# Performance work log

Hardware: AMD Instinct MI355X
Metric: run time of the kernel (lower is better)

The kernel has to match this reference:

```python
"""Hybrid macaron decoder layer with parallel gated token mixers and adaLN conditioning.

Inputs:
  x: (BATCH, SEQ, D_MODEL) residual stream
  c: (BATCH, D_MODEL) per-sequence conditioning vector
  per-layer parameters stacked along a leading DEPTH axis; final RMSNorm gain (D_MODEL,)
Output:
  (BATCH, SEQ, D_MODEL)

Per layer:
  x += 1/2 * gate1 * SwiGLU(adaLN1(RMSNorm(x)))
  x += gate2 * Mixer(adaLN2(RMSNorm(x)))
      Mixer: one combined input projection -> [stick-breaking attention heads | RG-LRU channel groups | merge gates]
             each branch projected to D_MODEL, merged by per-channel sigmoid gates, one output projection
  x += 1/2 * gate3 * SwiGLU(adaLN3(RMSNorm(x)))
then a final RMSNorm.
"""
import jax, jax.numpy as jnp
from jax import lax
import numpy as np

D_MODEL = 2048
BATCH = 4
SEQ = 4096
DEPTH = 1

N_ATTN_HEADS = 8
ATTN_HEAD_DIM = 128
ATTN_WIDTH = N_ATTN_HEADS * ATTN_HEAD_DIM
Q_BLOCK = 128
LRU_WIDTH = D_MODEL // 2
LRU_BLOCKS = 8
LRU_BLOCK = LRU_WIDTH // LRU_BLOCKS
CONV_WIDTH = 4
LRU_C = 8.0
D_FF = ((8 * D_MODEL // 3 + 255) // 256) * 256
N_MOD = 9
EPS = 1e-6

IN_WIDTHS = (ATTN_WIDTH, ATTN_WIDTH, ATTN_WIDTH, LRU_WIDTH, LRU_WIDTH, D_MODEL, D_MODEL)
IN_TOTAL = sum(IN_WIDTHS)
IN_SPLITS = tuple(int(s) for s in np.cumsum(IN_WIDTHS)[:-1])


def rms_norm(x, g):
    xf = x.astype(jnp.float32)
    y = xf * lax.rsqrt(jnp.mean(xf * xf, axis=-1, keepdims=True) + EPS)
    return (y * g.astype(jnp.float32)).astype(x.dtype)


def modulate(x, shift, scale):
    return x * (1.0 + scale[:, None, :]) + shift[:, None, :]


def swiglu(x, w_in, w_out):
    gate, up = jnp.split(x @ w_in, 2, axis=-1)
    return (jax.nn.silu(gate) * up) @ w_out


def causal_depthwise_conv(x, w, b):
    y = lax.conv_general_dilated(
        x, w[:, None, :].astype(x.dtype), window_strides=(1,),
        padding=[(CONV_WIDTH - 1, 0)],
        dimension_numbers=("NWC", "WIO", "NWC"),
        feature_group_count=x.shape[-1])
    return y + b


def stick_breaking_attention(q, k, v):
    """q, k, v: (B, H, S, Dh). o_t = sum_{s<t} beta_ts prod_{s<j<t}(1-beta_tj) v_s."""
    S = q.shape[2]
    scale = ATTN_HEAD_DIM ** -0.5
    outs = []
    for blk in range(S // Q_BLOCK):
        q0 = blk * Q_BLOCK
        n_keys = q0 + Q_BLOCK
        qb = q[:, :, q0:n_keys]
        kb = k[:, :, :n_keys]
        vb = v[:, :, :n_keys]
        z = jnp.einsum("bhqd,bhkd->bhqk", qb, kb).astype(jnp.float32) * scale
        t_idx = q0 + jnp.arange(Q_BLOCK)[:, None]
        s_idx = jnp.arange(n_keys)[None, :]
        before = s_idx < t_idx
        log_keep = jnp.where(before, jax.nn.log_sigmoid(-z), 0.0)
        rev = lax.cumsum(log_keep, axis=3, reverse=True)
        between = jnp.concatenate([rev[..., 1:], jnp.zeros_like(rev[..., :1])], axis=-1)
        w = jnp.where(before, jnp.exp(jax.nn.log_sigmoid(z) + between), 0.0)
        outs.append(jnp.einsum("bhqk,bhkd->bhqd", w.astype(vb.dtype), vb))
    return jnp.concatenate(outs, axis=2)


def rg_lru(x, w_r, b_r, w_i, b_i, lam):
    """x: (B, S, C). h_t = a_t h_{t-1} + sqrt(1-a_t^2) (i_t x_t), a_t = sigmoid(lam)^(c r_t)."""
    B, S, C = x.shape
    xb = x.reshape(B, S, LRU_BLOCKS, LRU_BLOCK)
    r = jax.nn.sigmoid(jnp.einsum("bsnc,ncd->bsnd", xb, w_r).reshape(B, S, C) + b_r)
    i = jax.nn.sigmoid(jnp.einsum("bsnc,ncd->bsnd", xb, w_i).reshape(B, S, C) + b_i)
    log_a = -LRU_C * r.astype(jnp.float32) * jax.nn.softplus(-lam.astype(jnp.float32))
    a = jnp.exp(log_a)
    u = jnp.sqrt(-jnp.expm1(2.0 * log_a)) * (i * x).astype(jnp.float32)

    def combine(left, right):
        a_l, b_l = left
        a_r, b_r2 = right
        return a_l * a_r, a_r * b_l + b_r2

    _, h = lax.associative_scan(combine, (a, u), axis=1)
    return h.astype(x.dtype)


def hybrid_mixer(h, w_in, conv_w, conv_b, w_r, b_r, w_i, b_i, lam, w_br_attn, w_br_lru, w_out):
    B, S, _ = h.shape
    q, k, v, xr, gr, g_attn, g_lru = jnp.split(h @ w_in, IN_SPLITS, axis=-1)

    def heads(t):
        return t.reshape(B, S, N_ATTN_HEADS, ATTN_HEAD_DIM).transpose(0, 2, 1, 3)

    y_attn = stick_breaking_attention(heads(q), heads(k), heads(v))
    y_attn = y_attn.transpose(0, 2, 1, 3).reshape(B, S, ATTN_WIDTH)

    xr = causal_depthwise_conv(xr, conv_w, conv_b)
    y_lru = rg_lru(xr, w_r, b_r, w_i, b_i, lam) * jax.nn.gelu(gr)

    merged = (jax.nn.sigmoid(g_attn) * (y_attn @ w_br_attn)
              + jax.nn.sigmoid(g_lru) * (y_lru @ w_br_lru))
    return merged @ w_out


def setup_inputs(seed: int = 0) -> dict:
    key = jax.random.key(seed)
    ks = jax.random.split(key, 24)
    f32 = jnp.float32

    def nrm(k, shape, std):
        return jax.random.normal(k, shape, f32) * std

    u = jax.random.uniform(ks[13], (DEPTH, LRU_WIDTH), f32, 0.9, 0.999)
    a0 = u ** (1.0 / LRU_C)
    lam = jnp.log(a0) - jnp.log1p(-a0)

    return {
        "x": nrm(ks[0], (BATCH, SEQ, D_MODEL), 1.0),
        "c": nrm(ks[1], (BATCH, D_MODEL), 1.0),
        "w_ada": nrm(ks[2], (DEPTH, D_MODEL, N_MOD * D_MODEL), 0.5 * D_MODEL ** -0.5),
        "b_ada": nrm(ks[3], (DEPTH, N_MOD * D_MODEL), 0.01),
        "norm_ffn1": 1.0 + nrm(ks[4], (DEPTH, D_MODEL), 0.01),
        "w_ffn1_in": nrm(ks[5], (DEPTH, D_MODEL, 2 * D_FF), D_MODEL ** -0.5),
        "w_ffn1_out": nrm(ks[6], (DEPTH, D_FF, D_MODEL), D_FF ** -0.5),
        "norm_mix": 1.0 + nrm(ks[7], (DEPTH, D_MODEL), 0.01),
        "w_in": nrm(ks[8], (DEPTH, D_MODEL, IN_TOTAL), D_MODEL ** -0.5),
        "conv_w": nrm(ks[9], (DEPTH, CONV_WIDTH, LRU_WIDTH), CONV_WIDTH ** -0.5),
        "conv_b": nrm(ks[10], (DEPTH, LRU_WIDTH), 0.01),
        "w_rg_gate": nrm(ks[11], (DEPTH, LRU_BLOCKS, LRU_BLOCK, LRU_BLOCK), LRU_BLOCK ** -0.5),
        "b_rg_gate": nrm(ks[12], (DEPTH, LRU_WIDTH), 0.01),
        "w_in_gate": nrm(ks[14], (DEPTH, LRU_BLOCKS, LRU_BLOCK, LRU_BLOCK), LRU_BLOCK ** -0.5),
        "b_in_gate": nrm(ks[15], (DEPTH, LRU_WIDTH), 0.01),
        "lru_lambda": lam,
        "w_branch_attn": nrm(ks[16], (DEPTH, ATTN_WIDTH, D_MODEL), ATTN_WIDTH ** -0.5),
        "w_branch_lru": nrm(ks[17], (DEPTH, LRU_WIDTH, D_MODEL), LRU_WIDTH ** -0.5),
        "w_out": nrm(ks[18], (DEPTH, D_MODEL, D_MODEL), D_MODEL ** -0.5),
        "norm_ffn2": 1.0 + nrm(ks[19], (DEPTH, D_MODEL), 0.01),
        "w_ffn2_in": nrm(ks[20], (DEPTH, D_MODEL, 2 * D_FF), D_MODEL ** -0.5),
        "w_ffn2_out": nrm(ks[21], (DEPTH, D_FF, D_MODEL), D_FF ** -0.5),
        "norm_final": 1.0 + nrm(ks[22], (D_MODEL,), 0.01),
    }


def reference(x, c, w_ada, b_ada, norm_ffn1, w_ffn1_in, w_ffn1_out, norm_mix, w_in,
              conv_w, conv_b, w_rg_gate, b_rg_gate, w_in_gate, b_in_gate, lru_lambda,
              w_branch_attn, w_branch_lru, w_out, norm_ffn2, w_ffn2_in, w_ffn2_out,
              norm_final):
    h = x
    c_act = jax.nn.silu(c)
    for l in range(DEPTH):
        mod = c_act @ w_ada[l] + b_ada[l]
        sh1, sc1, g1, sh2, sc2, g2, sh3, sc3, g3 = jnp.split(mod, N_MOD, axis=-1)

        y = modulate(rms_norm(h, norm_ffn1[l]), sh1, sc1)
        h = h + 0.5 * g1[:, None, :] * swiglu(y, w_ffn1_in[l], w_ffn1_out[l])

        y = modulate(rms_norm(h, norm_mix[l]), sh2, sc2)
        h = h + g2[:, None, :] * hybrid_mixer(
            y, w_in[l], conv_w[l], conv_b[l], w_rg_gate[l], b_rg_gate[l],
            w_in_gate[l], b_in_gate[l], lru_lambda[l],
            w_branch_attn[l], w_branch_lru[l], w_out[l])

        y = modulate(rms_norm(h, norm_ffn2[l]), sh3, sc3)
        h = h + 0.5 * g3[:, None, :] * swiglu(y, w_ffn2_in[l], w_ffn2_out[l])
    return rms_norm(h, norm_final)
```

## Files before the change

### kernel.hip

```cpp
#include <hip/hip_runtime.h>
#include <hip/hip_cooperative_groups.h>
#include <cstdio>
#include <cstdint>
namespace cg = cooperative_groups;

#define DI __device__ __forceinline__
#define LAS __attribute__((address_space(3)))

constexpr int T = 16384, D = 2048, DFF = 5632, SEQ = 4096;
constexpr int NMOD = 9 * D;
constexpr int PW = 8192;
constexpr float EPS = 1e-6f;
constexpr float LOG2E = 1.4426950408889634f;
constexpr float QSCALE = 0.08838834764831845f * 1.4426950408889634f;
constexpr int LDS_BYTES = 131072;

constexpr size_t WS_MOD   = 4096;
constexpr size_t WS_LSUM  = WS_MOD + (size_t)4 * NMOD * 4;
constexpr size_t WS_W1IN  = WS_LSUM + (size_t)256 * 1024 * 8;
constexpr size_t WS_W1OUT = WS_W1IN + (size_t)2 * DFF * D * 2;
constexpr size_t WS_W2IN  = WS_W1OUT + (size_t)D * DFF * 2;
constexpr size_t WS_W2OUT = WS_W2IN + (size_t)2 * DFF * D * 2;
constexpr size_t WS_WINM  = WS_W2OUT + (size_t)D * DFF * 2;
constexpr size_t WS_WV    = WS_WINM + (size_t)8192 * D * 2;
constexpr size_t WS_WBR   = WS_WV + (size_t)1024 * D * 2;
constexpr size_t WS_WO    = WS_WBR + (size_t)D * D * 2;
constexpr size_t WS_WG    = WS_WO + (size_t)D * D * 2;
constexpr size_t WS_Y     = WS_WG + (size_t)2 * 8 * 128 * 128 * 2;
constexpr size_t WS_P     = WS_Y + (size_t)T * D * 2;
constexpr size_t WS_VT    = WS_P + (size_t)T * PW * 2;
constexpr size_t WS_YM    = WS_VT + (size_t)1024 * T * 2;
constexpr size_t WS_END   = WS_YM + (size_t)T * D * 2;

typedef unsigned short bf16_t;
typedef short bf16x8 __attribute__((ext_vector_type(8)));
typedef float f32x4 __attribute__((ext_vector_type(4)));
typedef float f32x16 __attribute__((ext_vector_type(16)));
typedef float f32x2v __attribute__((ext_vector_type(2)));
typedef __bf16 bf16x2v __attribute__((ext_vector_type(2)));
typedef unsigned u32x4 __attribute__((ext_vector_type(4)));
typedef unsigned u32x2 __attribute__((ext_vector_type(2)));

DI unsigned pk_bf16(float lo, float hi) { f32x2v f = {lo, hi}; bf16x2v b = __builtin_convertvector(f, bf16x2v); return __builtin_bit_cast(unsigned, b); }
DI bf16_t to_bf16(float x) { return (bf16_t)(pk_bf16(x, 0.f) & 0xffffu); }
DI float bf_lo(unsigned u) { return __uint_as_float(u << 16); }
DI float bf_hi(unsigned u) { return __uint_as_float(u & 0xffff0000u); }
DI float bf_f(bf16_t h) { return __uint_as_float(((unsigned)h) << 16); }
DI float fast_exp2(float x) { return __builtin_amdgcn_exp2f(x); }
DI float fast_rcp(float x) { return __builtin_amdgcn_rcpf(x); }
DI float sigmoidf_(float x) { return fast_rcp(1.0f + fast_exp2(-x * LOG2E)); }

namespace pg8 {
#define PG8_LAS __attribute__((address_space(3)))
constexpr int BM = 256, BK = 64, HALF = 128, HTB = HALF * BK * 2, STAGE_BYTES = 8 * HTB, NXCD = 8, WGM = 8;
__host__ __device__ __forceinline__ int lds_byte(int r, int c) { const int st = (r >> 4) * 2 + (c >> 5), rr = r & 15, cc = c & 31, ob = rr * 64 + cc * 2; return st * 1024 + (ob ^ (((ob >> 9) & 1) << 5)); }
__host__ __device__ __forceinline__ void stage_rc(int b, int& R, int& C) { const int st = b / 1024, sb = b % 1024, swz = sb ^ (((sb >> 9) & 1) << 5); R = (st >> 1) * 16 + swz / 64; C = (st & 1) * 32 + (swz % 64) / 2; }
__host__ __device__ __forceinline__ int perm32(int rho) { const int n = rho >> 4, i = rho & 15; return 8 * (i >> 2) + 4 * n + (i & 3); }
struct Unit { int pm, pn; };
struct Gemm { const bf16_t* A; const bf16_t* Bt; int M, N, K; };
struct StaticOrder {
    int nM, nN, nwg, G, c, wgm;
    __host__ __device__ void init(int M, int N, int G_, int c_, int wgm_ = WGM) { nM = M / BM; nN = N / BM; nwg = nM * nN; G = G_; c = c_; wgm = wgm_; }
    __host__ __device__ bool next(int i, Unit& u) const {
        const long L = (long)i * G + c; if (L >= nwg) return false;
        int wgid = (int)L; { const int q = nwg / NXCD, r = nwg % NXCD, xcd = wgid % NXCD, off = wgid / NXCD; wgid = (xcd < r ? xcd * (q + 1) : r * (q + 1) + (xcd - r) * q) + off; }
        const int nig = wgm * nN, gid = wgid / nig, fm = gid * wgm, gsz = (nM - fm) < wgm ? (nM - fm) : wgm;
        u.pm = fm + ((wgid % nig) % gsz); u.pn = (wgid % nig) / gsz; return true;
    }
    __device__ __forceinline__ void a_ready(const Unit&) const {}
    __device__ __forceinline__ void done(const Unit&) const {}
};

struct EpiSwiGLU {
    static constexpr bool PERM = true, AFTER_DRAIN = false, MID = false;
    bf16_t* H;
    DI void mid(f32x4 (&)[2][2][4][2], const Unit&, int, int, int, int) const {}
    DI void operator()(const f32x4 (&acc)[2][2][4][2], const Unit& u, int wr, int wc, int fr, int fq) const {
        const int row0 = u.pm * BM + wr * 64 + fr, col0 = u.pn * HALF + wc * 32 + 8 * fq;
#pragma unroll
        for (int ai = 0; ai < 2; ++ai)
#pragma unroll
            for (int m = 0; m < 4; ++m) {
                float o[8];
#pragma unroll
                for (int n = 0; n < 2; ++n)
#pragma unroll
                    for (int j = 0; j < 4; ++j) { const float g = acc[ai][0][m][n][j], up = acc[ai][1][m][n][j]; o[n * 4 + j] = g * sigmoidf_(g) * up; }
                u32x4 w; w.x = pk_bf16(o[0], o[1]); w.y = pk_bf16(o[2], o[3]); w.z = pk_bf16(o[4], o[5]); w.w = pk_bf16(o[6], o[7]);
                *(u32x4*)(H + (size_t)(row0 + ai * HALF + m * 16) * DFF + col0) = w;
            }
    }
};
struct EpiResid {
    static constexpr bool PERM = false, AFTER_DRAIN = false, MID = false;
    const float* resid; float* out; const float* gmod; float coef;
    DI void mid(f32x4 (&)[2][2][4][2], const Unit&, int, int, int, int) const {}
    DI void operator()(const f32x4 (&acc)[2][2][4][2], const Unit& u, int wr, int wc, int fr, int fq) const {
        const int row0 = u.pm * BM + wr * 64 + fr, col0 = u.pn * BM + wc * 32 + 4 * fq;
        const float* gv = gmod + (size_t)(u.pm >> 4) * NMOD + col0;
        f32x4 g[2][2];
// ... 112 lines not shown
    S.a_ready(cur);
    if constexpr (SP2) {
        PG8_STAGE(PG8_SB(0, 0), cB, voffB); PG8_STAGE(PG8_SB(0, 1), cB + hstep, voffB); PG8_STAGE(PG8_SA(0, 0), cA, voffA); PG8_STAGE(PG8_SA(0, 1), cA + hstep, voffA);
        if (wr == 1) PG8_BAR;
        PG8_WAIT_V(2); PG8_BAR;
        PG8_STAGE(PG8_SB(1, 0), cB + kstep, voffB); PG8_STAGE(PG8_SA(1, 0), cA + kstep, voffA); PG8_STAGE(PG8_SB(1, 1), cB + hstep + kstep, voffB);
        PG8_WAIT_V(6); PG8_BAR;
    } else {
        PG8_STAGE(PG8_SB(0, 0), cB, voffB); PG8_STAGE(PG8_SA(0, 0), cA, voffA); PG8_STAGE(PG8_SB(0, 1), cB + hstep, voffB); PG8_STAGE(PG8_SA(0, 1), cA + hstep, voffA);
        if (wr == 1) PG8_BAR;
        PG8_WAIT_V(4); PG8_BAR;
        PG8_STAGE(PG8_SB(1, 0), cB + kstep, voffB); PG8_STAGE(PG8_SA(1, 0), cA + kstep, voffA); PG8_STAGE(PG8_SB(1, 1), cB + hstep + kstep, voffB);
        PG8_WAIT_V(6); PG8_BAR;
    }
    for (;;) {
        const bool has_next = S.next(ui + 1, nxt);
        const char* nA = has_next ? (const char*)g.A + (size_t)nxt.pm * tstep : cA; const char* nB = has_next ? (const char*)g.Bt + (size_t)nxt.pn * tstep : cB;
        for (int t = 0; t < nt; t += 2) {
            const bool last = (t == nt - 2);
            const char* a1 = cA + (size_t)(t + 1) * kstep;
            const char* a2 = last ? nA : cA + (size_t)(t + 2) * kstep; const char* b2 = last ? nB : cB + (size_t)(t + 2) * kstep;
            const char* a3 = a2 + kstep; const char* b3 = b2 + kstep;
            if (last && has_next) S.a_ready(nxt);
            if constexpr (Epi::MID) { PG8_SCHED; if (t == nt / 2) E.mid(acc, cur, wr, wc, fr, fq); PG8_SCHED; }
            if constexpr (SP2) {
            PG8_LDB(B0, 0, 0); PG8_LDB(B1, 0, 1); PG8_SCHED; PG8_LDA(At, 0, 0); PG8_STAGE(PG8_SA(1, 1), a1 + hstep, voffA);
            PG8_WAIT_V(8); PG8_WAIT_L(0); PG8_BAR; PG8_MMA(0, 0, At, B0); PG8_MMA(0, 1, At, B1); PG8_BAR; PG8_SCHED;
            PG8_LDA(At, 0, 1); PG8_STAGE(PG8_SB(0, 0), b2, voffB); PG8_STAGE(PG8_SB(0, 1), b2 + hstep, voffB); PG8_STAGE(PG8_SA(0, 0), a2, voffA);
            PG8_WAIT_V(8); PG8_WAIT_L(0); PG8_BAR; PG8_MMA(1, 0, At, B0); PG8_MMA(1, 1, At, B1); PG8_BAR; PG8_SCHED;
            PG8_LDB(B0, 1, 0); PG8_LDB(B1, 1, 1); PG8_SCHED; PG8_LDA(At, 1, 0); PG8_STAGE(PG8_SA(0, 1), a2 + hstep, voffA);
            PG8_WAIT_V(8); PG8_WAIT_L(0); PG8_BAR; PG8_MMA(0, 0, At, B0); PG8_MMA(0, 1, At, B1); PG8_BAR; PG8_SCHED;
            PG8_LDA(At, 1, 1); PG8_STAGE(PG8_SB(1, 0), b3, voffB); PG8_STAGE(PG8_SB(1, 1), b3 + hstep, voffB); PG8_STAGE(PG8_SA(1, 0), a3, voffA);
            PG8_WAIT_V(8); PG8_WAIT_L(0); PG8_BAR; PG8_MMA(1, 0, At, B0); PG8_MMA(1, 1, At, B1); PG8_BAR; PG8_SCHED;
            } else {
            PG8_LDB(B0, 0, 0); PG8_SCHED; PG8_LDA(At, 0, 0); PG8_STAGE(PG8_SA(1, 1), a1 + hstep, voffA);
            PG8_WAIT_L(8); PG8_BAR; PG8_WAIT_L(0); PG8_MMA(0, 0, At, B0); PG8_BAR; PG8_SCHED;
            PG8_LDB(B1, 0, 1); PG8_STAGE(PG8_SB(0, 0), b2, voffB);
            PG8_BAR; PG8_WAIT_L(0); PG8_MMA(0, 1, At, B1); PG8_BAR;
            PG8_LDA(At, 0, 1); PG8_STAGE(PG8_SA(0, 0), a2, voffA);
            PG8_BAR; PG8_WAIT_L(0); PG8_MMA(1, 0, At, B0); PG8_BAR; PG8_SCHED;
            PG8_STAGE(PG8_SB(0, 1), b2 + hstep, voffB);
            PG8_WAIT_V(6); PG8_BAR; PG8_MMA(1, 1, At, B1); PG8_BAR;
            PG8_LDB(B0, 1, 0); PG8_SCHED; PG8_LDA(At, 1, 0); PG8_STAGE(PG8_SA(0, 1), a2 + hstep, voffA);
            PG8_WAIT_L(8); PG8_BAR; PG8_WAIT_L(0); PG8_MMA(0, 0, At, B0); PG8_BAR; PG8_SCHED;
            PG8_LDB(B1, 1, 1); PG8_STAGE(PG8_SB(1, 0), b3, voffB);
            PG8_BAR; PG8_WAIT_L(0); PG8_MMA(0, 1, At, B1); PG8_BAR;
            PG8_LDA(At, 1, 1); PG8_STAGE(PG8_SA(1, 0), a3, voffA);
            PG8_BAR; PG8_WAIT_L(0); PG8_MMA(1, 0, At, B0); PG8_BAR; PG8_SCHED;
            PG8_STAGE(PG8_SB(1, 1), b3 + hstep, voffB);
            PG8_WAIT_V(6); PG8_BAR; PG8_MMA(1, 1, At, B1); PG8_BAR;
            }
        }
        if constexpr (ALIGN_EPI) { if (wr == 0) PG8_BAR; }
        if constexpr (!Epi::AFTER_DRAIN) { E(acc, cur, wr, wc, fr, fq); S.done(cur); }
        if (!has_next) break;
#pragma unroll
        for (int a = 0; a < 2; ++a)
#pragma unroll
            for (int b = 0; b < 2; ++b)
#pragma unroll
                for (int m = 0; m < 4; ++m)
#pragma unroll
                    for (int n = 0; n < 2; ++n) acc[a][b][m][n] = (f32x4){0.f, 0.f, 0.f, 0.f};
        cur = nxt; cA = nA; cB = nB; ++ui;
        if constexpr (ALIGN_EPI) { if (wr == 1) PG8_BAR; }
    }
    PG8_WAIT_V(0);
    if constexpr (!ALIGN_EPI) { if (wr == 0) PG8_BAR; }
    PG8_BAR;
    if constexpr (Epi::AFTER_DRAIN) { E.fused(acc, cur, wr, wc, fr, fq, lds, wid, lane); S.done(cur); }
#undef PG8_SA
#undef PG8_SB
#undef PG8_STAGE
#undef PG8_LDA
#undef PG8_LDB
#undef PG8_MMA
#undef PG8_WAIT_V
#undef PG8_WAIT_L
#undef PG8_BAR
#undef PG8_SCHED
}
}

struct Args { const float* in[23]; float* out; unsigned char* ws; int ph_lo, ph_hi; };
enum { I_X = 0, I_C, I_WADA, I_BADA, I_N1, I_W1IN, I_W1OUT, I_NMIX, I_WIN, I_CONVW, I_CONVB, I_WRG, I_BRG, I_WIG, I_BIG, I_LAM, I_WBA, I_WBL, I_WOUT, I_N2, I_W2IN, I_W2OUT, I_NF };

DI void conv_tile(LAS float* buf, const float* src, int lds_, bf16_t* dst, int ldd) {
    const int tid = threadIdx.x;
    float4 v[8];
#pragma unroll
    for (int i = 0; i < 8; ++i) { const int k = (tid >> 4) + 32 * i, cgp = tid & 15; v[i] = *(const float4*)(src + (size_t)k * lds_ + cgp * 4); }
#pragma unroll
    for (int i = 0; i < 8; ++i) { const int k = (tid >> 4) + 32 * i, cgp = tid & 15; LAS float* p = buf + k * 65 + cgp * 4; p[0] = v[i].x; p[1] = v[i].y; p[2] = v[i].z; p[3] = v[i].w; }
    __syncthreads();
#pragma unroll
    for (int i = 0; i < 4; ++i) { const int q = tid + 512 * i, g = q >> 6, kg = (g & 3) * 8 + (q & 7), n = (g >> 2) * 8 + ((q >> 3) & 7); float f[8];
#pragma unroll
        for (int j = 0; j < 8; ++j) f[j] = buf[(kg * 8 + j) * 65 + n];
        u32x4 o; o.x = pk_bf16(f[0], f[1]); o.y = pk_bf16(f[2], f[3]); o.z = pk_bf16(f[4], f[5]); o.w = pk_bf16(f[6], f[7]);
        *(u32x4*)(dst + (size_t)n * ldd + kg * 8) = o; }
    __syncthreads();
}
DI void conv_tile64(LAS float* buf, const float* src, int lds_, bf16_t* dst, int ldd) {
    const int tid = threadIdx.x;
#pragma unroll
    for (int i = 0; i < 2; ++i) { const int k = (tid >> 4) + 32 * i, cgp = tid & 15; const float4 v = *(const float4*)(src + (size_t)k * lds_ + cgp * 4);
        LAS float* p = buf + k * 65 + cgp * 4; p[0] = v.x; p[1] = v.y; p[2] = v.z; p[3] = v.w; }
    __syncthreads();
    { const int kg = tid & 7, n = tid >> 3; float f[8];
#pragma unroll
        for (int j = 0; j < 8; ++j) f[j] = buf[(kg * 8 + j) * 65 + n];
        u32x4 o; o.x = pk_bf16(f[0], f[1]); o.y = pk_bf16(f[2], f[3]); o.z = pk_bf16(f[4], f[5]); o.w = pk_bf16(f[6], f[7]);
        *(u32x4*)(dst + (size_t)n * ldd + kg * 8) = o; }
    __syncthreads();
}
DI void conv_job(LAS float* buf, int& rot, const float* src, int ldsrc, int K, int Nd, bf16_t* dst, int lddst, int koff, int map) {
    const int G = gridDim.x, KT = (map == 4) ? 64 : 256, tn_n = Nd >> 6, ntile = tn_n * (K / KT);
    for (int t = (int)((blockIdx.x + rot) % G); t < ntile; t += G) {
        const int tn = t % tn_n, tk = t / tn_n, n0 = tn * 64, k0 = tk * KT;
        if (map == 4) { conv_tile64(buf, src + (size_t)(n0 >> 7) * 16384 + (size_t)k0 * 128 + (n0 & 127), ldsrc, dst + (size_t)n0 * lddst + koff + k0, lddst); continue; }
        int c0 = n0;
        if (map == 1) { const int pn = n0 >> 8, rr = n0 & 255; c0 = rr < 128 ? 128 * pn + rr : DFF + 128 * pn + rr - 128; }
        else if (map == 2) c0 = n0 < 2048 ? n0 : n0 + 1024;
        else if (map == 3) c0 = 2048 + n0;
        conv_tile(buf, src + (size_t)k0 * ldsrc + c0, ldsrc, dst + (size_t)n0 * lddst + koff + k0, lddst);
    }
    rot = (rot + G - ntile % G) % G;
}
DI void mod_items(LAS float* lf, const float* c, const float* w_ada, const float* b_ada, float* mod) {
    const int tid = threadIdx.x;
    if (blockIdx.x >= 288) return;
    for (int i = tid; i < 8192; i += 512) { const float v = c[i]; lf[i] = v * sigmoidf_(v); }
    __syncthreads();
    LAS float* part = lf + 8192;
    for (int it = blockIdx.x; it < 288; it += gridDim.x) {
        const int col0 = it * 64, cgp = tid & 15, ks = tid >> 4;
        float acc[4][4];
#pragma unroll
        for (int b = 0; b < 4; ++b)
#pragma unroll
            for (int j = 0; j < 4; ++j) acc[b][j] = 0.f;
        const float* wp = w_ada + (size_t)(ks * 64) * NMOD + col0 + cgp * 4;
#pragma unroll 16
        for (int k = 0; k < 64; ++k) { const float4 w = *(const float4*)(wp + (size_t)k * NMOD);
#pragma unroll
            for (int b = 0; b < 4; ++b) { const float cv = lf[b * 2048 + ks * 64 + k]; acc[b][0] += cv * w.x; acc[b][1] += cv * w.y; acc[b][2] += cv * w.z; acc[b][3] += cv * w.w; } }
#pragma unroll
        for (int b = 0; b < 4; ++b)
#pragma unroll
            for (int j = 0; j < 4; ++j) part[(ks * 16 + cgp) * 16 + b * 4 + j] = acc[b][j];
        __syncthreads();
        if (tid < 256) { const int b = tid >> 6, cc = tid & 63; float s = 0.f;
            for (int k2 = 0; k2 < 32; ++k2) s += part[(k2 * 16 + (cc >> 2)) * 16 + b * 4 + (cc & 3)];
            mod[b * NMOD + col0 + cc] = s + b_ada[col0 + cc]; }
        __syncthreads();
    }
}

template <bool FINAL>
DI void norm_phase(const float* src, const float* gain, const float* mod, int ish, bf16_t* dst, float* dstf) {
    const int lane = threadIdx.x & 63, wave = threadIdx.x >> 6;
    for (int r = blockIdx.x * 8 + wave; r < T; r += gridDim.x * 8) {
        const float* xp = src + (size_t)r * D; f32x4 v[8]; float ss = 0.f;
#pragma unroll
        for (int i = 0; i < 8; ++i) { v[i] = *(const f32x4*)(xp + (i * 64 + lane) * 4); ss += v[i][0] * v[i][0] + v[i][1] * v[i][1] + v[i][2] * v[i][2] + v[i][3] * v[i][3]; }
#pragma unroll
        for (int off = 32; off >= 1; off >>= 1) ss += __shfl_xor(ss, off);
        const float rstd = rsqrtf(ss * (1.0f / D) + EPS);
        const float* sh = mod + (size_t)(r >> 12) * NMOD + ish * D; const float* sc = sh + D;
#pragma unroll
        for (int i = 0; i < 8; ++i) { const int col = (i * 64 + lane) * 4; const f32x4 g = *(const f32x4*)(gain + col);
            f32x4 y = v[i] * rstd * g;
            if (FINAL) *(f32x4*)(dstf + (size_t)r * D + col) = y;
            else { const f32x4 s4 = *(const f32x4*)(sh + col), c4 = *(const f32x4*)(sc + col); y = y * (1.0f + c4) + s4;
                u32x2 w; w.x = pk_bf16(y[0], y[1]); w.y = pk_bf16(y[2], y[3]); *(u32x2*)(dst + (size_t)r * D + col) = w; } }
    }
}

constexpr int AT_KROW = 272, AT_VROW = 144, AT_KB = 64 * AT_KROW, AT_BUF = AT_KB + 128 * AT_VROW;
DI f32x16 attn_qk(const LAS unsigned char* kp, const bf16x8 (&qf)[8]) {
    f32x16 s;
#pragma unroll
    for (int i = 0; i < 16; ++i) s[i] = 0.f;
#pragma unroll
    for (int ks = 0; ks < 8; ++ks) { const bf16x8 a = *(const LAS bf16x8*)(kp + ks * 32); s = __builtin_amdgcn_mfma_f32_32x32x16_bf16(a, qf[ks], s, 0, 0, 0); }
    return s;
}
template <bool MASKED>
DI void attn_ew(const f32x16& s, float& C, int half, int ks0, int tq, bf16x8& pf0, bf16x8& pf1) {
    float kp_[16];
#pragma unroll
    for (int i = 0; i < 16; ++i) kp_[i] = fast_rcp(1.0f + fast_exp2(s[i]));
    if (MASKED) {
#pragma unroll
        for (int i = 0; i < 16; ++i) { const int key = ks0 + 16 * (i >> 3) + 8 * half + (i & 7); kp_[i] = key < tq ? kp_[i] : 1.0f; } }
    float d[16]; float PA = 1.0f, PB = 1.0f;
#pragma unroll
    for (int i = 15; i >= 8; --i) { const float nx = PB * kp_[i]; d[i] = PB - nx; PB = nx; }
#pragma unroll
    for (int i = 7; i >= 0; --i) { const float nx = PA * kp_[i]; d[i] = PA - nx; PA = nx; }
    const float PAo = __shfl_xor(PA, 32), PBo = __shfl_xor(PB, 32);
    const float stB = half ? C : C * PBo;
    const float stA = half ? C * (PB * PBo) : C * (PBo * PB) * PAo;
    C = C * ((PA * PAo) * (PB * PBo));
    u32x4 p0, p1;
    p0.x = pk_bf16(d[0] * stA, d[1] * stA); p0.y = pk_bf16(d[2] * stA, d[3] * stA); p0.z = pk_bf16(d[4] * stA, d[5] * stA); p0.w = pk_bf16(d[6] * stA, d[7] * stA);
    p1.x = pk_bf16(d[8] * stB, d[9] * stB); p1.y = pk_bf16(d[10] * stB, d[11] * stB); p1.z = pk_bf16(d[12] * stB, d[13] * stB); p1.w = pk_bf16(d[14] * stB, d[15] * stB);
    pf0 = __builtin_bit_cast(bf16x8, p0); pf1 = __builtin_bit_cast(bf16x8, p1);
}
DI void attn_pv(const LAS unsigned char* vp0, const bf16x8& pf0, const bf16x8& pf1, f32x16 (&o)[4]) {
#pragma unroll
    for (int d = 0; d < 4; ++d) { const LAS unsigned char* vp = vp0 + d * 32 * AT_VROW;
        const bf16x8 v0 = *(const LAS bf16x8*)(vp), v1 = *(const LAS bf16x8*)(vp + 32);
        o[d] = __builtin_amdgcn_mfma_f32_32x32x16_bf16(v0, pf0, o[d], 0, 0, 0);
        o[d] = __builtin_amdgcn_mfma_f32_32x32x16_bf16(v1, pf1, o[d], 0, 0, 0); }
}
DI void attn_item(LAS unsigned char* lds, const bf16_t* P, const bf16_t* VT, bf16_t* YM, int b, int h, int qb) {
    const int tid = threadIdx.x, lane = tid & 63, wave = __builtin_amdgcn_readfirstlane(tid >> 6), l32 = lane & 31, half = lane >> 5;
    const int t0 = qb * 256 + wave * 32, tq = t0 + l32;
    const size_t tokbase = (size_t)b * SEQ;
    bf16x8 qf[8];
    { const bf16_t* qp = P + (tokbase + tq) * PW + h * 128 + 8 * half;
#pragma unroll
      for (int ks = 0; ks < 8; ++ks) qf[ks] = *(const bf16x8*)(qp + 16 * ks); }
    f32x16 o[4];
#pragma unroll
    for (int d = 0; d < 4; ++d)
#pragma unroll
        for (int i = 0; i < 16; ++i) o[d][i] = 0.f;
    float C = 1.0f;
    const int ktmax = qb * 4 + 3;
    const bf16_t* Kg = P + tokbase * PW + 1024 + h * 128;
    const bf16_t* Vg = VT + (size_t)(h * 128) * T + tokbase;
    unsigned ko[2], vo[2]; int kl[2], vl[2];
#pragma unroll
    for (int i = 0; i < 2; ++i) { const int p = tid + 512 * i; const int key = p >> 4, part = p & 15; ko[i] = (unsigned)(key * PW + part * 8); kl[i] = key * AT_KROW + part * 16;
        const int d = p >> 3, pv = p & 7; vo[i] = (unsigned)(d * T + pv * 8); vl[i] = AT_KB + d * AT_VROW + pv * 16; }
    u32x4 rk[2], rv[2];
    { const bf16_t* kb = Kg + (size_t)ktmax * 64 * PW; const bf16_t* vb = Vg + ktmax * 64;
#pragma unroll
      for (int i = 0; i < 2; ++i) { rk[i] = *(const u32x4*)(kb + ko[i]); rv[i] = *(const u32x4*)(vb + vo[i]); } }
#pragma unroll
    for (int i = 0; i < 2; ++i) { *(LAS u32x4*)(lds + kl[i]) = rk[i]; *(LAS u32x4*)(lds + vl[i]) = rv[i]; }
#pragma unroll
    for (int ks = 0; ks < 8; ++ks) asm volatile("" : "+v"(qf[ks]));
    __syncthreads();
    const int pir = (l32 & 0x13) | ((l32 & 8) >> 1) | ((l32 & 4) << 1);
    const int koff = pir * AT_KROW + half * 16, voff = l32 * AT_VROW + half * 16;
    int cur = 0;
    for (int kt = ktmax; kt >= 0; --kt) {
        if (kt > 0) { const bf16_t* kb = Kg + (size_t)(kt - 1) * 64 * PW; const bf16_t* vb = Vg + (kt - 1) * 64;
#pragma unroll
            for (int i = 0; i < 2; ++i) { rk[i] = *(const u32x4*)(kb + ko[i]); rv[i] = *(const u32x4*)(vb + vo[i]); } }
        const LAS unsigned char* Kb = lds + cur * AT_BUF + koff; const LAS unsigned char* Vb = lds + cur * AT_BUF + AT_KB + voff;
        if (kt * 64 + 63 < t0) {
            bf16x8 pa0, pa1, pb0, pb1;
            const f32x16 s1 = attn_qk(Kb + 32 * AT_KROW, qf);
            const f32x16 s0 = attn_qk(Kb, qf);
            attn_ew<false>(s1, C, half, 0, 0, pa0, pa1);
            attn_pv(Vb + 64, pa0, pa1, o);
            attn_ew<false>(s0, C, half, 0, 0, pb0, pb1);
            attn_pv(Vb, pb0, pb1, o);
        } else {
#pragma unroll
            for (int sub = 1; sub >= 0; --sub) {
                const int ks0 = kt * 64 + 32 * sub;
                if (ks0 >= t0 + 31) continue;
                bf16x8 pa0, pa1;
                const f32x16 s = attn_qk(Kb + sub * 32 * AT_KROW, qf);
                attn_ew<true>(s, C, half, ks0, tq, pa0, pa1);
                attn_pv(Vb + 64 * sub, pa0, pa1, o);
            }
        }
        if (kt > 0) { LAS unsigned char* nb = lds + (cur ^ 1) * AT_BUF;
#pragma unroll
            for (int i = 0; i < 2; ++i) { *(LAS u32x4*)(nb + kl[i]) = rk[i]; *(LAS u32x4*)(nb + vl[i]) = rv[i]; } }
        __syncthreads();
        cur ^= 1;
    }
    bf16_t* yp = YM + (tokbase + tq) * D + h * 128 + 4 * half;
#pragma unroll
    for (int d = 0; d < 4; ++d)
#pragma unroll
        for (int q4 = 0; q4 < 4; ++q4) { u32x2 w; w.x = pk_bf16(o[d][q4 * 4], o[d][q4 * 4 + 1]); w.y = pk_bf16(o[d][q4 * 4 + 2], o[d][q4 * 4 + 3]); *(u32x2*)(yp + d * 32 + q4 * 8) = w; }
}

// ... 25 lines not shown
#pragma unroll
        for (int t = 0; t < 16; ++t) grv[t] = gp[(size_t)t * PW];
        const float* sp = q.lsum + ((size_t)(bq * 64 + sgi * 16) * 1024 + ch) * 2;
        f32x2v sv[16];
#pragma unroll
        for (int j = 0; j < 16; ++j) sv[j] = *(const f32x2v*)(sp + (size_t)j * 2048);
#pragma unroll
        for (int j = 0; j < 16; ++j) { const bool ok = (sgi * 16 + j) < lc; const float aj = ok ? sv[j][0] : 1.0f, hj = ok ? sv[j][1] : 0.f; cH = aj * cH + hj; cA *= aj; }
    }
    const float w0 = q.conv_w[ch], w1 = q.conv_w[1024 + ch], w2 = q.conv_w[2048 + ch], w3 = q.conv_w[3072 + ch], cb = q.conv_b[ch];
    const int c2 = wave * 16 + fr, ch2 = n * 128 + c2; const float brv = q.b_r[ch2], biv = q.b_i[ch2]; const float L = -8.0f * log1pf(expf(-q.lam[ch2]));
#pragma unroll
    for (int t = 0; t < 16; ++t) { const float y = w0 * bf_f(xr[t]) + w1 * bf_f(xr[t + 1]) + w2 * bf_f(xr[t + 2]) + w3 * bf_f(xr[t + 3]) + cb;
        xcf[(sgi * 16 + t) * 129 + c] = y; *(LAS bf16_t*)(xcb + (sgi * 16 + t) * 272 + c * 2) = to_bf16(y); }
    if (pass == 2) { sg[1024 + sgi * 128 + c] = cA; sg[1536 + sgi * 128 + c] = cH; }
    __syncthreads();
    f32x4 ar[4], ai[4];
#pragma unroll
    for (int m = 0; m < 4; ++m) { ar[m] = (f32x4){0.f, 0.f, 0.f, 0.f}; ai[m] = (f32x4){0.f, 0.f, 0.f, 0.f}; }
#pragma unroll
    for (int ks = 0; ks < 4; ++ks)
#pragma unroll
        for (int m = 0; m < 4; ++m) { const bf16x8 av = *(const LAS bf16x8*)(xcb + (m * 16 + fr) * 272 + (ks * 32 + fq * 8) * 2);
            ar[m] = __builtin_amdgcn_mfma_f32_16x16x32_bf16(av, wbr[ks], ar[m], 0, 0, 0); ai[m] = __builtin_amdgcn_mfma_f32_16x16x32_bf16(av, wbi[ks], ai[m], 0, 0, 0); }
#pragma unroll
    for (int m = 0; m < 4; ++m)
#pragma unroll
        for (int j = 0; j < 4; ++j) { const int t = m * 16 + fq * 4 + j; const float r = sigmoidf_(ar[m][j] + brv), ig = sigmoidf_(ai[m][j] + biv);
            const float lga = r * L; const float av = fast_exp2(lga * LOG2E); const float x = 2.0f * lga;
            const float om = -x * (1.0f + x * 0.5f * (1.0f + x * (1.0f / 3.0f) * (1.0f + x * 0.25f * (1.0f + x * 0.2f * (1.0f + x * (1.0f / 6.0f))))));
            la[t * 129 + c2] = av; lu[t * 129 + c2] = sqrtf(om) * ig * xcf[t * 129 + c2]; }
    __syncthreads();
    float av_[16], uv_[16];
#pragma unroll
    for (int t = 0; t < 16; ++t) { av_[t] = la[(sgi * 16 + t) * 129 + c]; uv_[t] = lu[(sgi * 16 + t) * 129 + c]; }
    { float A = 1.0f, H = 0.f;
#pragma unroll
      for (int t = 0; t < 16; ++t) { H = av_[t] * H + uv_[t]; A *= av_[t]; }
      sg[sgi * 128 + c] = A; sg[512 + sgi * 128 + c] = H; }
    __syncthreads();
    if (pass == 1) {
        if (tid < 128) { float A2 = sg[c], H2 = sg[512 + c];
#pragma unroll
            for (int s2 = 1; s2 < 4; ++s2) { const float as = sg[s2 * 128 + c], hs = sg[512 + s2 * 128 + c]; H2 = as * H2 + hs; A2 *= as; }
            *(f32x2v*)(q.lsum + ((size_t)ck * 1024 + ch) * 2) = (f32x2v){A2, H2}; }
    } else {
        float hc = 0.f;
#pragma unroll
        for (int s2 = 0; s2 < 4; ++s2) hc = sg[1024 + s2 * 128 + c] * hc + sg[1536 + s2 * 128 + c];
#pragma unroll
        for (int s2 = 0; s2 < 3; ++s2) { if (s2 < sgi) hc = sg[s2 * 128 + c] * hc + sg[512 + s2 * 128 + c]; }
        bf16_t* yp = q.YM + (tok0 + sgi * 16) * D + 1024 + ch;
#pragma unroll
        for (int t = 0; t < 16; ++t) { hc = av_[t] * hc + uv_[t];
            const float g = bf_f(grv[t]); const float ge = g * sigmoidf_(1.5957691216057308f * (g + 0.044715f * g * g * g));
            yp[(size_t)t * D] = to_bf16(hc * ge); }
    }
    __syncthreads();
}

constexpr int NPH = 14;
__global__ void __launch_bounds__(512, 2) fwd(Args a) {
    extern __shared__ __attribute__((aligned(16))) unsigned char lds_raw[];
    LAS unsigned char* lds = (LAS unsigned char*)lds_raw;
    cg::grid_group grid = cg::this_grid();
    const int lo = a.ph_lo, hi = a.ph_hi, G = gridDim.x, bx = blockIdx.x;
    unsigned char* ws = a.ws;
    float* mod = (float*)(ws + WS_MOD); float* lsum = (float*)(ws + WS_LSUM);
    bf16_t* W1IN = (bf16_t*)(ws + WS_W1IN); bf16_t* W1OUT = (bf16_t*)(ws + WS_W1OUT); bf16_t* W2IN = (bf16_t*)(ws + WS_W2IN); bf16_t* W2OUT = (bf16_t*)(ws + WS_W2OUT);
    bf16_t* WINM = (bf16_t*)(ws + WS_WINM); bf16_t* WV = (bf16_t*)(ws + WS_WV); bf16_t* WBR = (bf16_t*)(ws + WS_WBR); bf16_t* WO = (bf16_t*)(ws + WS_WO); bf16_t* WG = (bf16_t*)(ws + WS_WG);
    bf16_t* Y = (bf16_t*)(ws + WS_Y); bf16_t* P = (bf16_t*)(ws + WS_P); bf16_t* Hb = P; bf16_t* VT = (bf16_t*)(ws + WS_VT); bf16_t* YM = (bf16_t*)(ws + WS_YM); bf16_t* MG = Y;
    float* out = a.out;
#ifndef PHASE_MASK
#define PHASE_MASK 0x3fff
#endif
#define IN(k) (((PHASE_MASK >> (k)) & 1) && lo <= (k) && (k) < hi)
#ifndef DUPMASK
#define DUPMASK 0
#endif
#ifndef DUPCNT
#define DUPCNT 1
#endif
#define REP(k) for (int rep_ = 0; rep_ < 1 + DUPCNT * ((DUPMASK >> (k)) & 1); ++rep_)
#define SEAM(k) do { if (IN(k) && IN((k) + 1)) grid.sync(); } while (0)
    using namespace pg8;
    if (IN(0)) REP(0) {
        mod_items((LAS float*)lds, a.in[I_C], a.in[I_WADA], a.in[I_BADA], mod);
        LAS float* buf = (LAS float*)lds; int rot = 0;
        conv_job(buf, rot, a.in[I_W1IN], 2 * DFF, D, 2 * DFF, W1IN, D, 0, 1);
        conv_job(buf, rot, a.in[I_W1OUT], D, DFF, D, W1OUT, DFF, 0, 0);
        conv_job(buf, rot, a.in[I_WIN], 9216, D, 8192, WINM, D, 0, 2);
        conv_job(buf, rot, a.in[I_WIN], 9216, D, 1024, WV, D, 0, 3);
        conv_job(buf, rot, a.in[I_WBA], D, 1024, D, WBR, D, 0, 0);
        conv_job(buf, rot, a.in[I_WBL], D, 1024, D, WBR, D, 1024, 0);
        conv_job(buf, rot, a.in[I_WOUT], D, D, D, WO, D, 0, 0);
        conv_job(buf, rot, a.in[I_WRG], 128, 128, 1024, WG, 128, 0, 4);
        conv_job(buf, rot, a.in[I_WIG], 128, 128, 1024, WG + 8 * 128 * 128, 128, 0, 4);
        conv_job(buf, rot, a.in[I_W2IN], 2 * DFF, D, 2 * DFF, W2IN, D, 0, 1);
        conv_job(buf, rot, a.in[I_W2OUT], D, DFF, D, W2OUT, DFF, 0, 0);
    }
    SEAM(0);
    if (IN(1)) REP(1) norm_phase<false>(a.in[I_X], a.in[I_N1], mod, 0, Y, nullptr);
    SEAM(1);
    if (IN(2) && ((DUPMASK >> 2) & 1)) { Gemm g{Y, W1IN, T, 2 * DFF, D}; StaticOrder S; S.init(T, 2 * DFF, G, bx); EpiSwiGLU E{Hb}; gemm_phase<EpiSwiGLU, StaticOrder, true, true>(lds, g, S, E); }
    if (IN(2)) { Gemm g{Y, W1IN, T, 2 * DFF, D}; StaticOrder S; S.init(T, 2 * DFF, G, bx); EpiSwiGLU E{Hb}; gemm_phase<EpiSwiGLU, StaticOrder, true, true>(lds, g, S, E); }
    SEAM(2);
    if (IN(3) && ((DUPMASK >> 3) & 1)) { Gemm g{Hb, W1OUT, T, D, DFF}; StaticOrder S; S.init(T, D, G, bx, 4); EpiResid E{a.in[I_X], out, mod + 2 * D, 0.5f}; gemm_phase<EpiResid, StaticOrder, true, true>(lds, g, S, E); }
    if (IN(3)) { Gemm g{Hb, W1OUT, T, D, DFF}; StaticOrder S; S.init(T, D, G, bx, 4); EpiResid E{a.in[I_X], out, mod + 2 * D, 0.5f}; gemm_phase<EpiResid, StaticOrder, true, true>(lds, g, S, E); }
    SEAM(3);
    if (IN(4)) norm_phase<false>(out, a.in[I_NMIX], mod, 3, Y, nullptr);
    SEAM(4);
    if (IN(5)) {
        { Gemm g{Y, WINM, T, 8192, D}; StaticOrder S; S.init(T, 8192, G, bx); EpiP E{P, PW, 4, QSCALE}; gemm_phase<EpiP, StaticOrder, true, true>(lds, g, S, E); }
        { Gemm g{WV, Y, 1024, T, D}; StaticOrder S; S.init(1024, T, G, bx); EpiP E{VT, T, 0, 1.0f}; gemm_phase<EpiP, StaticOrder, true, true>(lds, g, S, E); }
    }
    SEAM(5);
    LruP lq{P, WG, a.in[I_CONVW], a.in[I_CONVB], a.in[I_BRG], a.in[I_BIG], a.in[I_LAM], lsum, YM};
    if (IN(6)) {
        REP(6) for (int p0 = bx; p0 < 256; p0 += G) { const int p = (G == 256) ? ((p0 & 7) * 32 + (p0 >> 3)) : p0;
            const int bh = p >> 3, jp = p & 7; attn_item(lds, P, VT, YM, bh >> 3, bh & 7, 15 - jp); attn_item(lds, P, VT, YM, bh >> 3, bh & 7, jp); }
        REP(14) for (int it = bx; it < 2048; it += G) lru_item(lds, lq, it >> 3, it & 7, 1);
    }
    SEAM(6);
    if (IN(7)) REP(7) { for (int it = bx; it < 2048; it += G) lru_item(lds, lq, it >> 3, it & 7, 2); }
    SEAM(7);
    if (IN(8)) { Gemm g{YM, WBR, T, D, D}; StaticOrder S; S.init(T, D, G, bx, 4); EpiBranch E{P, MG}; gemm_phase<EpiBranch, StaticOrder, true, true>(lds, g, S, E); }
    SEAM(8);
    if (IN(9)) { Gemm g{MG, WO, T, D, D}; StaticOrder S; S.init(T, D, G, bx, 4); EpiResid E{out, out, mod + 5 * D, 1.0f}; gemm_phase<EpiResid, StaticOrder, true, true>(lds, g, S, E); }
    SEAM(9);
    if (IN(10)) norm_phase<false>(out, a.in[I_N2], mod, 6, Y, nullptr);
    SEAM(10);
    if (IN(11)) { Gemm g{Y, W2IN, T, 2 * DFF, D}; StaticOrder S; S.init(T, 2 * DFF, G, bx); EpiSwiGLU E{Hb}; gemm_phase<EpiSwiGLU, StaticOrder, true, true>(lds, g, S, E); }
    SEAM(11);
    if (IN(12)) { Gemm g{Hb, W2OUT, T, D, DFF}; StaticOrder S; S.init(T, D, G, bx, 4); EpiResid E{out, out, mod + 8 * D, 0.5f}; gemm_phase<EpiResid, StaticOrder, true, true>(lds, g, S, E); }
    SEAM(12);
    if (IN(13)) norm_phase<true>(out, a.in[I_NF], mod, 0, nullptr, out);
}

#ifndef ONE_LAUNCH
#define ONE_LAUNCH 1
#endif
extern "C" void kernel_launch(void* const* d_in, const int* in_sizes, int n_in, void* d_out, int out_size, void* d_ws, size_t ws_size, hipStream_t stream) {
    static int grid = 0;
    if (grid == 0) {
        if (n_in != 23 || out_size != T * D || ws_size < WS_END) { fprintf(stderr, "kernel_launch: unexpected shapes (n_in %d out %d ws %zu need %zu)\n", n_in, out_size, ws_size, (size_t)WS_END); grid = -1; return; }
        int dev = 0, cus = 0, per_cu = 0;
        hipGetDevice(&dev); hipDeviceGetAttribute(&cus, hipDeviceAttributeMultiprocessorCount, dev);
        if (hipFuncSetAttribute((const void*)fwd, hipFuncAttributeMaxDynamicSharedMemorySize, LDS_BYTES) != hipSuccess) { fprintf(stderr, "kernel_launch: hipFuncSetAttribute failed\n"); grid = -1; return; }
        if (hipOccupancyMaxActiveBlocksPerMultiprocessor(&per_cu, (const void*)fwd, 512, LDS_BYTES) != hipSuccess || per_cu < 1) { fprintf(stderr, "kernel_launch: occupancy query says %d\n", per_cu); per_cu = 1; }
        (void)hipGetLastError();
        grid = cus * per_cu;
        if (grid > 256) grid = 256;
    }
    if (grid < 0) return;
    Args a{};
    for (int i = 0; i < 23; ++i) a.in[i] = (const float*)d_in[i];
    a.out = (float*)d_out; a.ws = (unsigned char*)d_ws;
#if ONE_LAUNCH
    a.ph_lo = 0; a.ph_hi = NPH;
    void* args[] = {&a};
    hipError_t e = hipLaunchCooperativeKernel((const void*)fwd, dim3(grid), dim3(512), args, LDS_BYTES, stream);
    if (e != hipSuccess) fprintf(stderr, "cooperative launch failed: %s (grid %d)\n", hipGetErrorString(e), grid);
#else
    for (int ph = 0; ph < NPH; ++ph) { a.ph_lo = ph; a.ph_hi = ph + 1; hipLaunchKernelGGL(fwd, dim3(grid), dim3(512), LDS_BYTES, stream, a); }
#endif
}
```

Measured before the change: 3.652 ms.

## Replace cooperative grid.sync with hierarchical per-XCD atomic barrier

Swaps the cooperative-groups grid barrier between phases for a custom two-level barrier. Blocks first count arrivals on per-XCD counters, and one leader per XCD then meets the other leaders at a top-level counter. Per-block counts are discovered at startup, cached in LDS, and the barrier words are zeroed by a memset before each launch. The aim is to cut cross-die atomic traffic and the latency of the full-grid sync, at the cost of a spin-wait with a timeout escape that could silently break correctness if it fires. It also makes a small rearrangement of the stick-breaking scale products.

```diff
diff --git a/kernel.hip b/kernel.hip
--- a/kernel.hip
+++ b/kernel.hip
@@ -13,9 +13,11 @@
 constexpr float EPS = 1e-6f;
 constexpr float LOG2E = 1.4426950408889634f;
 constexpr float QSCALE = 0.08838834764831845f * 1.4426950408889634f;
-constexpr int LDS_BYTES = 131072;
-
-constexpr size_t WS_MOD   = 4096;
+constexpr int LDS_MAIN = 131072;
+constexpr int LDS_BYTES = LDS_MAIN + 16;
+
+constexpr size_t WS_BAR   = 0;
+constexpr size_t WS_MOD   = 16384;
 constexpr size_t WS_LSUM  = WS_MOD + (size_t)4 * NMOD * 4;
 constexpr size_t WS_W1IN  = WS_LSUM + (size_t)256 * 1024 * 8;
 constexpr size_t WS_W1OUT = WS_W1IN + (size_t)2 * DFF * D * 2;
@@ -294,6 +296,75 @@
 }
 }
 
+#define XB_TMO      128
+#define XB_XCNT(j)  (256  + 64 * (j))
+#define XB_XSUB(j)  (1280 + 64 * (j))
+#define XB_XGEN(j)  (2304 + 64 * (j))
+#define XB_TOP      3328
+#define XB_TOPGEN   3392
+#define XCD_BAR_WORDS 3456
+#define XB_SPIN_CAP (1u << 18)
+
+__device__ __forceinline__ unsigned xb_ld(unsigned* p)              { return __hip_atomic_load(p, __ATOMIC_RELAXED, __HIP_MEMORY_SCOPE_AGENT); }
+__device__ __forceinline__ unsigned xb_add(unsigned* p, unsigned v) { return __hip_atomic_fetch_add(p, v, __ATOMIC_RELAXED, __HIP_MEMORY_SCOPE_AGENT); }
+__device__ __forceinline__ unsigned xb_xcc_id() { return (unsigned)__builtin_amdgcn_s_getreg((3 << 11) | 20) & 0xFu; }
+#define XB_SPIN(cond, bar) do { unsigned _sp = 0; while (cond) { __builtin_amdgcn_s_sleep(1); \
+    if ((++_sp & 255u) == 0u) { if (xb_ld(&(bar)[XB_TMO])) break; if (_sp > XB_SPIN_CAP) { atomicAdd(&(bar)[XB_TMO], 1u); break; } } } } while (0)
+
+struct XcdBarrier {
+    unsigned* bar; unsigned x;
+    volatile LAS unsigned* st;
+};
+
+__device__ __forceinline__ XcdBarrier xcd_barrier_post(unsigned* bar, volatile LAS unsigned* st) {
+    XcdBarrier b; b.bar = bar; b.x = xb_xcc_id(); b.st = st;
+    if (threadIdx.x == 0) (void)xb_add(&bar[XB_XCNT(b.x)], 1u);
+    return b;
+}
+__device__ __forceinline__ void xcd_barrier_complete(unsigned* bar, unsigned x, unsigned& nloc, unsigned& nx) {
+    const unsigned G = gridDim.x * gridDim.y * gridDim.z;
+    unsigned sum, cnt, mine, sp = 0u;
+    for (;;) {
+        sum = 0u; cnt = 0u; mine = 0u;
+#pragma unroll
+        for (unsigned j = 0; j < 16; ++j) { const unsigned c = xb_ld(&bar[XB_XCNT(j)]); sum += c; cnt += (c > 0u) ? 1u : 0u; mine = (j == x) ? c : mine; }
+        if (sum == G) break;
+        __builtin_amdgcn_s_sleep(1);
+        if ((++sp & 255u) == 0u) { if (xb_ld(&bar[XB_TMO])) break; if (sp > XB_SPIN_CAP) { atomicAdd(&bar[XB_TMO], 1u); break; } }
+    }
+    nloc = mine > 0u ? mine : 1u; nx = cnt > 0u ? cnt : 1u;
+}
+
+__device__ __forceinline__ void xcd_barrier(const XcdBarrier& b) {
+    asm volatile("s_waitcnt vmcnt(0)" ::: "memory");
+    __syncthreads();
+    if (threadIdx.x == 0) {
+        unsigned* bar = b.bar;
+        __builtin_amdgcn_s_waitcnt(0);
+        unsigned nloc = b.st[0], nx = b.st[1];
+        if (nloc == 0u) { xcd_barrier_complete(bar, b.x, nloc, nx); b.st[0] = nloc; b.st[1] = nx; }
+        const unsigned old = xb_add(&bar[XB_XSUB(b.x)], 1u);
+        const unsigned gen = old / nloc;
+        if (old + 1u == (gen + 1u) * nloc) {
+            __builtin_amdgcn_fence(__ATOMIC_RELEASE, "agent");
+            asm volatile("s_waitcnt vmcnt(0)" ::: "memory");
+            const unsigned og = xb_add(&bar[XB_TOP], 1u);
+            const unsigned tg = og / nx;
+            if (og + 1u == (tg + 1u) * nx) xb_add(&bar[XB_TOPGEN], 1u);
+            else XB_SPIN(xb_ld(&bar[XB_TOPGEN]) == tg, bar);
+            __builtin_amdgcn_fence(__ATOMIC_ACQUIRE, "agent");
+            xb_add(&bar[XB_XGEN(b.x)], 1u);
+            asm volatile("s_waitcnt vmcnt(0)" ::: "memory");
+        } else {
+            XB_SPIN(xb_ld(&bar[XB_XGEN(b.x)]) == gen, bar);
+            __builtin_amdgcn_fence(__ATOMIC_ACQUIRE, "agent");
+            asm volatile("s_waitcnt vmcnt(0)" ::: "memory");
+        }
+    }
+    __syncthreads();
+}
+
+
 struct Args { const float* in[23]; float* out; unsigned char* ws; int ph_lo, ph_hi; };
 enum { I_X = 0, I_C, I_WADA, I_BADA, I_N1, I_W1IN, I_W1OUT, I_NMIX, I_WIN, I_CONVW, I_CONVB, I_WRG, I_BRG, I_WIG, I_BIG, I_LAM, I_WBA, I_WBL, I_WOUT, I_N2, I_W2IN, I_W2OUT, I_NF };
 
@@ -412,8 +483,9 @@
 #pragma unroll
     for (int i = 7; i >= 0; --i) { const float nx = PA * kp_[i]; d[i] = PA - nx; PA = nx; }
     const float PAo = __shfl_xor(PA, 32), PBo = __shfl_xor(PB, 32);
-    const float stB = half ? C : C * PBo;
-    const float stA = half ? C * (PB * PBo) : C * (PBo * PB) * PAo;
+    const float t1 = C * PBo, t3 = C * (PB * PBo), t4 = t3 * PAo;
+    const float stB = half ? C : t1;
+    const float stA = half ? t3 : t4;
     C = C * ((PA * PAo) * (PB * PBo));
     u32x4 p0, p1;
     p0.x = pk_bf16(d[0] * stA, d[1] * stA); p0.y = pk_bf16(d[2] * stA, d[3] * stA); p0.z = pk_bf16(d[4] * stA, d[5] * stA); p0.w = pk_bf16(d[6] * stA, d[7] * stA);
@@ -605,7 +677,12 @@
 #define DUPCNT 1
 #endif
 #define REP(k) for (int rep_ = 0; rep_ < 1 + DUPCNT * ((DUPMASK >> (k)) & 1); ++rep_)
-#define SEAM(k) do { if (IN(k) && IN((k) + 1)) grid.sync(); } while (0)
+#define SEAM(k) do { if (IN(k) && IN((k) + 1)) xcd_barrier(xbar); } while (0)
+    if (threadIdx.x < 4) ((LAS unsigned*)(lds + LDS_MAIN))[threadIdx.x] = 0u;
+    __syncthreads();
+    XcdBarrier xbar; xbar.bar = (unsigned*)(ws + WS_BAR); xbar.x = 0; xbar.st = (volatile LAS unsigned*)(lds + LDS_MAIN);
+    if (hi - lo > 1) xbar = xcd_barrier_post((unsigned*)(ws + WS_BAR), (volatile LAS unsigned*)(lds + LDS_MAIN));
+    if (hi > 1000) grid.sync();
     using namespace pg8;
     if (IN(0)) REP(0) {
         mod_items((LAS float*)lds, a.in[I_C], a.in[I_WADA], a.in[I_BADA], mod);
@@ -623,6 +700,9 @@
         conv_job(buf, rot, a.in[I_W2OUT], D, DFF, D, W2OUT, DFF, 0, 0);
     }
     SEAM(0);
+#ifdef EXTRA_SYNCS
+    for (int es = 0; es < EXTRA_SYNCS; ++es) xcd_barrier(xbar);
+#endif
     if (IN(1)) REP(1) norm_phase<false>(a.in[I_X], a.in[I_N1], mod, 0, Y, nullptr);
     SEAM(1);
     if (IN(2) && ((DUPMASK >> 2) & 1)) { Gemm g{Y, W1IN, T, 2 * DFF, D}; StaticOrder S; S.init(T, 2 * DFF, G, bx); EpiSwiGLU E{Hb}; gemm_phase<EpiSwiGLU, StaticOrder, true, true>(lds, g, S, E); }
@@ -680,6 +760,7 @@
     for (int i = 0; i < 23; ++i) a.in[i] = (const float*)d_in[i];
     a.out = (float*)d_out; a.ws = (unsigned char*)d_ws;
 #if ONE_LAUNCH
+    if (hipMemsetAsync((char*)d_ws + WS_BAR, 0, 16384, stream) != hipSuccess) { fprintf(stderr, "kernel_launch: memset of the barrier words failed\n"); return; }
     a.ph_lo = 0; a.ph_hi = NPH;
     void* args[] = {&a};
     hipError_t e = hipLaunchCooperativeKernel((const void*)fwd, dim3(grid), dim3(512), args, LDS_BYTES, stream);
```

After: 3.404 ms. -6.8%, faster.
